# Optimization experiments

Hardware: AMD Instinct MI355X
Metric: run time of the kernel (lower is better)

Reference implementation:

```python
import functools
import jax, jax.numpy as jnp
from jax import lax
import numpy as np

D_MODEL = 2048
BATCH = 32
SEQ = 256
DEPTH = 4
DEC_BATCH = 2
DEC_SEQ = 1024
PAST_LEN = 512

GRID_W = 64
HEAD_DIM = 128
ATT_HEADS = 8
KV_HEADS = 2
Q_PER_KV = ATT_HEADS // KV_HEADS
ATT_DIM = ATT_HEADS * HEAD_DIM
KV_DIM = KV_HEADS * HEAD_DIM
WINDOW = 128
BLOCK = 128
ATT_SCALE = HEAD_DIM ** -0.5
ROPE_THETA = 10000.0
ROPE_FREQS = HEAD_DIM // 4
HG_HEADS = 8
HG_DK = 128
HG_DV = 128
HG_DIM = HG_HEADS * HG_DK
HG_VDIM = HG_HEADS * HG_DV
HG_CHUNK = 32
MIX_DIM = ATT_DIM + HG_VDIM
IN_DIM = ATT_DIM + 2 * KV_DIM + 3 * HG_DIM + 2 * HG_VDIM
D_FF = 4 * D_MODEL
LN_EPS = 1e-5
RMS_EPS = 1e-6
DEEPNORM_ALPHA = (2 * DEPTH) ** 0.25
DEEPNORM_BETA = (8 * DEPTH) ** -0.25
NEG_INF = -1e30
F32 = jnp.float32


def layer_norm(x, g, b):
    xf = x.astype(F32)
    xc = xf - jnp.mean(xf, -1, keepdims=True)
    var = jnp.mean(xc * xc, -1, keepdims=True)
    return (xc * lax.rsqrt(var + LN_EPS) * g.astype(F32) + b.astype(F32)).astype(x.dtype)


def rms_norm(x, g):
    xf = x.astype(F32)
    return (xf * lax.rsqrt(jnp.mean(xf * xf, -1, keepdims=True) + RMS_EPS) * g.astype(F32)).astype(x.dtype)


def modulation(c, w_mod_l, b_mod_l):
    return jnp.split(jax.nn.silu(c) @ w_mod_l + b_mod_l, 6, axis=-1)


def modulate(x, shift, scale):
    return x * (1 + scale) + shift


def split_in(z):
    cuts = np.cumsum([ATT_DIM, KV_DIM, KV_DIM, HG_DIM, HG_DIM, HG_DIM, HG_VDIM]).tolist()
    return jnp.split(z, cuts, axis=-1)


def axial_angles(n_tokens):
    rows = n_tokens // GRID_W
    row = jnp.repeat(jnp.arange(rows, dtype=F32), GRID_W)
    col = jnp.tile(jnp.arange(GRID_W, dtype=F32), rows)
    inv = ROPE_THETA ** (-jnp.arange(ROPE_FREQS, dtype=F32) / ROPE_FREQS)
    return row[:, None] * inv, col[:, None] * inv


def rope_axis(x, ang):
    cos = jnp.cos(ang).astype(x.dtype)[None, :, None, :]
    sin = jnp.sin(ang).astype(x.dtype)[None, :, None, :]
    x1, x2 = x[..., :ROPE_FREQS], x[..., ROPE_FREQS:]
    return jnp.concatenate([x1 * cos - x2 * sin, x1 * sin + x2 * cos], -1)


def axial_rope(x, ang_r, ang_c):
    half = HEAD_DIM // 2
    return jnp.concatenate([rope_axis(x[..., :half], ang_r), rope_axis(x[..., half:], ang_c)], -1)


def softmax_with_sink(s, sink):
    sk = sink.astype(F32).reshape(KV_HEADS, Q_PER_KV, 1, 1)
    m = jnp.maximum(jnp.max(s, -1, keepdims=True), sk)
    e = jnp.exp(s - m)
    return e / (jnp.sum(e, -1, keepdims=True) + jnp.exp(sk - m))


def context_attention(q, k, v, sink):
    B, T = q.shape[0], q.shape[1]
    nb = T // BLOCK
    qb = jnp.swapaxes(q.reshape(B, nb, BLOCK, KV_HEADS, Q_PER_KV, HEAD_DIM), 0, 1)

    def one_block(qblk):
        s = jnp.einsum('bqgrd,bkgd->bgrqk', qblk, k, preferred_element_type=F32) * ATT_SCALE
        p = softmax_with_sink(s, sink).astype(v.dtype)
        return jnp.einsum('bgrqk,bkgd->bqgrd', p, v)

    o = lax.map(one_block, qb)
    return jnp.swapaxes(o, 0, 1).reshape(B, T, ATT_DIM)


def latent_attention(q, k, v, sink, ang_r, ang_c, k_ctx, v_ctx):
    B, T = q.shape[0], q.shape[1]
    nb = T // BLOCK
    q = axial_rope(q, ang_r, ang_c)
    k = axial_rope(k, ang_r, ang_c)
    qb = q.reshape(B, nb, BLOCK, KV_HEADS, Q_PER_KV, HEAD_DIM)

    def neighbours(a):
        ap = jnp.pad(a, ((0, 0), (BLOCK, BLOCK), (0, 0), (0, 0))).reshape(B, nb + 2, BLOCK, KV_HEADS, HEAD_DIM)
        return jnp.concatenate([ap[:, :-2], ap[:, 1:-1], ap[:, 2:]], axis=2)

    kb, vb = neighbours(k), neighbours(v)
    qpos = jnp.arange(nb)[:, None] * BLOCK + jnp.arange(BLOCK)[None, :]
    kpos = jnp.arange(nb)[:, None] * BLOCK - BLOCK + jnp.arange(3 * BLOCK)[None, :]
    kp = kpos[:, None, :]
    valid = (kp >= 0) & (kp < T) & (jnp.abs(kp - qpos[:, :, None]) <= WINDOW)
    s_loc = jnp.einsum('bnqgrd,bnkgd->bngrqk', qb, kb, preferred_element_type=F32) * ATT_SCALE
    s_loc = jnp.where(valid[None, :, None, None], s_loc, NEG_INF)
    s_ctx = jnp.einsum('bnqgrd,bpgd->bngrqp', qb, k_ctx, preferred_element_type=F32) * ATT_SCALE
    p = softmax_with_sink(jnp.concatenate([s_loc, s_ctx], -1), sink).astype(v.dtype)
    o = (jnp.einsum('bngrqk,bnkgd->bnqgrd', p[..., :3 * BLOCK], vb)
         + jnp.einsum('bngrqp,bpgd->bnqgrd', p[..., 3 * BLOCK:], v_ctx))
    return o.reshape(B, T, ATT_DIM)


def hgrn_chunk_scan(q, k, v, log_f, s0):
    B, T, H, _ = q.shape
    n, C = T // HG_CHUNK, HG_CHUNK

    def chunks(a):
        return a.reshape(B, n, C, H, a.shape[-1]).astype(F32)

    qc, kc, vc = chunks(q), chunks(k), chunks(v)
    b = jnp.cumsum(chunks(log_f), axis=2)
    b_mid = b[:, :, C // 2 - 1:C // 2]
    b_last = b[:, :, C - 1:C]
    a = jnp.einsum('bnthk,bnshk->bnhts', qc * jnp.exp(b - b_mid), kc * jnp.exp(b_mid - b))
    a = jnp.where(jnp.tril(jnp.ones((C, C), bool)), a, 0.0)
    o_intra = jnp.einsum('bnhts,bnshv->bnthv', a, vc)
    decay = jnp.exp(b_last[:, :, 0])
    u = jnp.einsum('bnshk,bnshv->bnhkv', kc * jnp.exp(b_last - b), vc)

    def step(s, inp):
        d, uu = inp
        return d[..., None] * s + uu, s

    s_final, s_starts = lax.scan(step, s0.astype(F32), (jnp.moveaxis(decay, 1, 0), jnp.moveaxis(u, 1, 0)))
    o_inter = jnp.einsum('bnthk,bnhkv->bnthv', qc * jnp.exp(b), jnp.moveaxis(s_starts, 0, 1))
    o = (o_intra + o_inter).reshape(B, T, H, v.shape[-1])
    return o.astype(v.dtype), s_final.astype(v.dtype)


def hgrn_mixer(hq, hff, hfb, hi, hgt, lb_f, lb_b, norm_g, s_f0, s_b0):
    B, T, _ = hq.shape
    q = jax.nn.silu(hq).reshape(B, T, HG_HEADS, HG_DK)
    v = hi.reshape(B, T, HG_HEADS, HG_DV)

    def gates(z, lb):
        zf = z.reshape(B, T, HG_HEADS, HG_DK).astype(F32)
        lbh = lb.reshape(HG_HEADS, HG_DK)
        log_f = jnp.log(lbh + (1 - lbh) * jax.nn.sigmoid(zf))
        k = ((1 - lbh) * jax.nn.sigmoid(-zf)).astype(v.dtype)
        return log_f, k

    logf_f, k_f = gates(hff, lb_f)
    logf_b, k_b = gates(hfb, lb_b)
    o_f, s_f = hgrn_chunk_scan(q, k_f, v, logf_f, s_f0)
    flip = lambda a: jnp.flip(a, axis=1)
    o_b, s_b = hgrn_chunk_scan(flip(q), flip(k_b), flip(v), flip(logf_b), s_b0)
    o = rms_norm(o_f + flip(o_b), norm_g) * jax.nn.silu(hgt.reshape(B, T, HG_HEADS, HG_DV))
    return o.reshape(B, T, HG_VDIM), s_f, s_b


def lower_bounds(lb_logits):
    p = jax.nn.softmax(lb_logits.astype(F32), axis=0)
    cs = jnp.cumsum(p, axis=0)
    return cs - cs[0:1]


def sq_relu_mlp(h, w_up, w_down):
    return jnp.square(jax.nn.relu(h @ w_up)) @ w_down


def hybrid_layer(x, mods, w_in_l, sink_l, attn_g_l, lb_f_l, lb_b_l, hg_g_l, w_o_l, ln_g_l, ln_b_l,
                 w_up_l, w_down_l, s_f0, s_b0, attend):
    shift1, scale1, gate1, shift2, scale2, gate2 = mods
    B, T, _ = x.shape
    h = modulate(x, shift1, scale1)
    q, k, v, hq, hff, hfb, hi, hgt = split_in(h @ w_in_l)
    q = q.reshape(B, T, ATT_HEADS, HEAD_DIM)
    k = k.reshape(B, T, KV_HEADS, HEAD_DIM)
    v = v.reshape(B, T, KV_HEADS, HEAD_DIM)
    att = rms_norm(attend(q, k, v, sink_l), attn_g_l)
    hg, s_f, s_b = hgrn_mixer(hq, hff, hfb, hi, hgt, lb_f_l, lb_b_l, hg_g_l, s_f0, s_b0)
    mix = jnp.concatenate([att, hg], -1) @ w_o_l
    x = layer_norm(DEEPNORM_ALPHA * x + gate1 * mix, ln_g_l[0], ln_b_l[0])
    ffn = sq_relu_mlp(modulate(x, shift2, scale2), w_up_l, w_down_l)
    x = layer_norm(DEEPNORM_ALPHA * x + gate2 * ffn, ln_g_l[1], ln_b_l[1])
    return x, k, v, s_f, s_b


def setup_inputs(seed: int = 0) -> dict:
    key = jax.random.key(seed)
    ks = jax.random.split(key, 20)

    def nrm(k, shape, s):
        return jax.random.normal(k, shape, F32) * s

    return {
        'x_prompt': nrm(ks[0], (BATCH, SEQ, D_MODEL), 1.0),
        'x_sample': nrm(ks[1], (DEC_BATCH, DEC_SEQ, D_MODEL), 1.0),
        'cache_k': nrm(ks[2], (DEC_BATCH, DEPTH, PAST_LEN, KV_HEADS, HEAD_DIM), 1.0),
        'cache_v': nrm(ks[3], (DEC_BATCH, DEPTH, PAST_LEN, KV_HEADS, HEAD_DIM), 1.0),
        'state_hgrn_fwd': nrm(ks[4], (DEC_BATCH, DEPTH, HG_HEADS, HG_DK, HG_DV), 0.5),
        'state_hgrn_bwd': nrm(ks[5], (DEC_BATCH, DEPTH, HG_HEADS, HG_DK, HG_DV), 0.5),
        'c': nrm(ks[6], (DEC_BATCH, D_MODEL), 1.0),
        'c_ctx': nrm(ks[7], (D_MODEL,), 1.0),
        'w_mod': nrm(ks[8], (DEPTH, D_MODEL, 6 * D_MODEL), 0.5 * D_MODEL ** -0.5),
        'b_mod': nrm(ks[9], (DEPTH, 6 * D_MODEL), 0.02),
        'w_in': nrm(ks[10], (DEPTH, D_MODEL, IN_DIM), D_MODEL ** -0.5),
        'attn_sink': nrm(ks[11], (DEPTH, ATT_HEADS), 0.5),
        'attn_norm_g': 1.0 + nrm(ks[12], (DEPTH, ATT_DIM), 0.02),
        'hg_lb_logits': nrm(ks[13], (2, DEPTH, HG_DIM), 0.5),
        'hg_norm_g': 1.0 + nrm(ks[14], (DEPTH, HG_DV), 0.02),
        'w_o': nrm(ks[15], (DEPTH, MIX_DIM, D_MODEL), MIX_DIM ** -0.5 * DEEPNORM_BETA),
        'ln_g': 1.0 + nrm(ks[16], (DEPTH, 2, D_MODEL), 0.02),
        'ln_b': nrm(ks[17], (DEPTH, 2, D_MODEL), 0.02),
        'w_up': nrm(ks[18], (DEPTH, D_MODEL, D_FF), D_MODEL ** -0.5),
        'w_down': nrm(ks[19], (DEPTH, D_FF, D_MODEL), D_FF ** -0.5 * DEEPNORM_BETA),
    }


def reference(x_prompt, x_sample, cache_k, cache_v, state_hgrn_fwd, state_hgrn_bwd, c, c_ctx,
              w_mod, b_mod, w_in, attn_sink, attn_norm_g, hg_lb_logits, hg_norm_g, w_o, ln_g, ln_b,
              w_up, w_down):
    lb_fwd = lower_bounds(hg_lb_logits[0]).astype(x_prompt.dtype)
    lb_bwd = lower_bounds(hg_lb_logits[1]).astype(x_prompt.dtype)
    Bp = x_prompt.shape[0]
    Ts = x_sample.shape[1]
    ang_r, ang_c = axial_angles(Ts)
    zero_state = jnp.zeros((Bp, HG_HEADS, HG_DK, HG_DV), x_prompt.dtype)
    xp, xs = x_prompt, x_sample
    new_k, new_v, new_sf, new_sb = [], [], [], []
    for l in range(DEPTH):
        mods_ctx = modulation(c_ctx, w_mod[l], b_mod[l])
        xp, k_c, v_c, s_f, s_b = hybrid_layer(
            xp, mods_ctx, w_in[l], attn_sink[l], attn_norm_g[l], lb_fwd[l], lb_bwd[l], hg_norm_g[l],
            w_o[l], ln_g[l], ln_b[l], w_up[l], w_down[l], zero_state, zero_state, context_attention)
        new_k.append(k_c)
        new_v.append(v_c)
        new_sf.append(s_f)
# ... rest of the reference not shown
```

## Files before the change

kernel.hip:

```cpp
#include <hip/hip_runtime.h>
#include <cstdio>
#include <cstdint>
namespace pg8 {
#define PG8_LAS __attribute__((address_space(3)))
typedef unsigned short bf16_t;
typedef short bf16x8 __attribute__((ext_vector_type(8)));
typedef float f32x4 __attribute__((ext_vector_type(4)));
typedef unsigned u32x4 __attribute__((ext_vector_type(4)));
constexpr int BM = 256, BK = 64, HALF = 128, HTB = HALF * BK * 2  , STAGE_BYTES = 8 * HTB, NXCD = 8, WGM = 8;

__host__ __device__ __forceinline__ int lds_byte(int r, int c) { const int st = (r >> 4) * 2 + (c >> 5), rr = r & 15, cc = c & 31, ob = rr * 64 + cc * 2; return st * 1024 + (ob ^ (((ob >> 9) & 1) << 5)); }
__host__ __device__ __forceinline__ void stage_rc(int b, int& R, int& C) { const int st = b / 1024, sb = b % 1024, swz = sb ^ (((sb >> 9) & 1) << 5); R = (st >> 1) * 16 + swz / 64; C = (st & 1) * 32 + (swz % 64) / 2; }
__host__ __device__ __forceinline__ int perm32(int rho) { const int n = rho >> 4, i = rho & 15; return 8 * (i >> 2) + 4 * n + (i & 3); }

struct Unit { int pm, pn, ks; };
struct Gemm { const bf16_t* A; const bf16_t* Bt; int M, N, K, ld; size_t ksA, ksB; };

struct StaticOrder {
    int nM, nN, nwg, G, c;
    __host__ __device__ void init(int M, int N, int G_, int c_) { nM = M / BM; nN = N / BM; nwg = nM * nN; G = G_; c = c_; }
    __host__ __device__ bool next(int i, Unit& u) const {
        const long L = (long)i * G + c; if (L >= nwg) return false;
        int wgid = (int)L; { const int q = nwg / NXCD, r = nwg % NXCD, xcd = wgid % NXCD, off = wgid / NXCD; wgid = (xcd < r ? xcd * (q + 1) : r * (q + 1) + (xcd - r) * q) + off; }
        const int nig = WGM * nN, gid = wgid / nig, fm = gid * WGM, gsz = (nM - fm) < WGM ? (nM - fm) : WGM;
// ... 455 lines not shown
}
#define XB_TMO      128
#define XB_XCNT(j)  (256  + 64 * (j))
#define XB_XSUB(j)  (1280 + 64 * (j))
#define XB_XGEN(j)  (2304 + 64 * (j))
#define XB_TOP      3328
#define XB_TOPGEN   3392
#define XCD_BAR_WORDS 3456
#define XB_SPIN_CAP (1u << 18)
__device__ __forceinline__ unsigned xb_ld(unsigned* p)              { return __hip_atomic_load(p, __ATOMIC_RELAXED, __HIP_MEMORY_SCOPE_AGENT); }
__device__ __forceinline__ unsigned xb_add(unsigned* p, unsigned v) { return __hip_atomic_fetch_add(p, v, __ATOMIC_RELAXED, __HIP_MEMORY_SCOPE_AGENT); }
__device__ __forceinline__ unsigned xb_xcc_id() { return (unsigned)__builtin_amdgcn_s_getreg((3 << 11) | 20) & 0xFu; }
#define XB_SPIN(cond, bar) do { unsigned _sp = 0; while (cond) { __builtin_amdgcn_s_sleep(1); \
    if ((++_sp & 255u) == 0u) { if (xb_ld(&(bar)[XB_TMO])) break; if (_sp > XB_SPIN_CAP) { atomicAdd(&(bar)[XB_TMO], 1u); break; } } } } while (0)
struct XcdBarrier { unsigned* bar; unsigned x; volatile LAS unsigned* st; };
__device__ __forceinline__ XcdBarrier xcd_barrier_post(unsigned* bar, volatile LAS unsigned* st) {
    XcdBarrier b; b.bar = bar; b.x = xb_xcc_id(); b.st = st;
    if (threadIdx.x == 0) (void)xb_add(&bar[XB_XCNT(b.x)], 1u);
    return b;
}
__device__ __forceinline__ void xcd_barrier_complete(unsigned* bar, unsigned x, unsigned& nloc, unsigned& nx) {
    const unsigned G = gridDim.x * gridDim.y * gridDim.z;
    unsigned sum, cnt, mine, sp = 0u;
    for (;;) {
        sum = 0u; cnt = 0u; mine = 0u;
#pragma unroll
        for (unsigned j = 0; j < 16; ++j) { const unsigned c = xb_ld(&bar[XB_XCNT(j)]); sum += c; cnt += (c > 0u) ? 1u : 0u; mine = (j == x) ? c : mine; }
        if (sum == G) break;
        __builtin_amdgcn_s_sleep(1);
        if ((++sp & 255u) == 0u) { if (xb_ld(&bar[XB_TMO])) break; if (sp > XB_SPIN_CAP) { atomicAdd(&bar[XB_TMO], 1u); break; } }
    }
    nloc = mine > 0u ? mine : 1u; nx = cnt > 0u ? cnt : 1u;
}
__device__ __forceinline__ void xcd_barrier(const XcdBarrier& b) {
    asm volatile("s_waitcnt vmcnt(0)" ::: "memory");
    __syncthreads();
    if (threadIdx.x == 0) {
        unsigned* bar = b.bar;
        __builtin_amdgcn_s_waitcnt(0);
        unsigned nloc = b.st[0], nx = b.st[1];
        if (nloc == 0u) { xcd_barrier_complete(bar, b.x, nloc, nx); b.st[0] = nloc; b.st[1] = nx; }
        const unsigned old = xb_add(&bar[XB_XSUB(b.x)], 1u);
        const unsigned gen = old / nloc;
        if (old + 1u == (gen + 1u) * nloc) {
            __builtin_amdgcn_fence(__ATOMIC_RELEASE, "agent");
            asm volatile("s_waitcnt vmcnt(0)" ::: "memory");
            const unsigned og = xb_add(&bar[XB_TOP], 1u);
            const unsigned tg = og / nx;
            if (og + 1u == (tg + 1u) * nx) xb_add(&bar[XB_TOPGEN], 1u);
            else XB_SPIN(xb_ld(&bar[XB_TOPGEN]) == tg, bar);
            __builtin_amdgcn_fence(__ATOMIC_ACQUIRE, "agent");
            xb_add(&bar[XB_XGEN(b.x)], 1u);
            asm volatile("s_waitcnt vmcnt(0)" ::: "memory");
        } else {
            XB_SPIN(xb_ld(&bar[XB_XGEN(b.x)]) == gen, bar);
            __builtin_amdgcn_fence(__ATOMIC_ACQUIRE, "agent");
            asm volatile("s_waitcnt vmcnt(0)" ::: "memory");
        }
    }
    __syncthreads();
}

struct Args { const float* in[20]; float* out; unsigned char* ws; };
typedef const __attribute__((address_space(4))) Args* KArgs;
#define GIN(i) ((const float*)(const GAS float*)(A->in[i]))
struct Frame { LAS unsigned char* lds; unsigned* ctl; unsigned char* ws; float* out; int tid, lane, wave, vcu, G; };

__device__ __forceinline__ float wave_sum(float v) {
#pragma unroll
    for (int o = 1; o < 64; o <<= 1) v += __shfl_xor(v, o);
    return v;
}
__device__ __forceinline__ float wave_max(float v) {
#pragma unroll
    for (int o = 1; o < 64; o <<= 1) v = fmaxf(v, __shfl_xor(v, o));
    return v;
}

__host__ __device__ __forceinline__ int rope_col(int d) { return (d & 64) | ((d & 31) << 1) | ((d >> 5) & 1); }
template <bool QKPERM>
__device__ __forceinline__ void p0_transpose_item(const float* W, int K, int N, bf16* WT, LAS float* scr, int item, int lane) {
    const int nblk = N / 32, kb = item / nblk, nb = item % nblk, k0 = 64 * kb, n0 = 32 * nb;
    float v[32];
#pragma unroll
    for (int i = 0; i < 32; ++i) { const int kk = 2 * i + (lane >> 5); v[i] = W[(size_t)(k0 + kk) * N + n0 + (lane & 31)]; }
#pragma unroll
    for (int i = 0; i < 32; ++i) { const int kk = 2 * i + (lane >> 5); scr[kk * 33 + (lane & 31)] = v[i]; }
    LDS_WAIT(); asm volatile("" ::: "memory");
    const int c = lane & 7;
#pragma unroll
    for (int j = 0; j < 4; ++j) { const int n = (lane >> 3) + 8 * j; const LAS float* s = scr + (8 * c) * 33 + n;
        v4u o; o.x = pk2(s[0 * 33], s[1 * 33]); o.y = pk2(s[2 * 33], s[3 * 33]); o.z = pk2(s[4 * 33], s[5 * 33]); o.w = pk2(s[6 * 33], s[7 * 33]);
        int nr = n0 + n; if (QKPERM && nr < 1280) nr = (nr & ~127) | rope_col(nr & 127);
        *(GAS v4u*)(WT + (size_t)nr * K + k0 + 8 * c) = o; }
    LDS_WAIT(); asm volatile("" ::: "memory");
}

__device__ __forceinline__ void mods_item(const Frame& F, KArgs A, const LAS float* sil, int mi) {
    const int l = mi / 96, cb = mi % 96; const int c4 = (F.lane & 31) * 4, kh = F.lane >> 5;
    const float* W = GIN(8) + (size_t)l * 2048 * 12288 + cb * 128 + c4;
    f32x4 a0 = {0.f, 0.f, 0.f, 0.f}, a1 = a0, a2 = a0;
    const float* Wp = W + (size_t)kh * 12288;
    for (int i0 = 0; i0 < 1024; i0 += 16) {
        f32x4 w[16];
#pragma unroll
        for (int j = 0; j < 16; ++j) w[j] = *(const f32x4*)(Wp + (size_t)(2 * j) * 12288);
        Wp += (size_t)32 * 12288;
#pragma unroll
        for (int j = 0; j < 16; ++j) { const int k = 2 * (i0 + j) + kh; a0 += sil[k] * w[j]; a1 += sil[2048 + k] * w[j]; a2 += sil[4096 + k] * w[j]; }
    }
#pragma unroll
    for (int e = 0; e < 4; ++e) { a0[e] += __shfl_xor(a0[e], 32); a1[e] += __shfl_xor(a1[e], 32); a2[e] += __shfl_xor(a2[e], 32); }
    if (F.lane < 32) {
        const f32x4 bias = *(const f32x4*)(GIN(9) + l * 12288 + cb * 128 + c4);
        float* M = (float*)(F.ws + WS_MODS) + (size_t)(l * 3) * 12288 + cb * 128 + c4;
        *(f32x4*)(M) = a0 + bias; *(f32x4*)(M + 12288) = a1 + bias; *(f32x4*)(M + 2 * 12288) = a2 + bias;
    }
}

__device__ __forceinline__ void p0_prologue(const Frame& F, KArgs A) {
    LAS float* sil = (LAS float*)(F.lds + 73728);
    for (int e = F.tid; e < 3 * 2048; e += 512) { const int j = e >> 11, k = e & 2047; const float c = (j == 0) ? GIN(7)[k] : GIN(6)[(j - 1) * 2048 + k]; sil[e] = c / (1.f + __expf(-c)); }
    __syncthreads();
    for (int mi = F.vcu + F.G * F.wave; mi < 384; mi += F.G * 8) mods_item(F, A, sil, mi);
    if (blockIdx.x == 0) {
        float* rope = (float*)(F.ws + WS_ROPE);
        for (int e = F.tid; e < 80 * 32; e += 512) { const int p = e >> 5, i = e & 31; const int pos = p < 16 ? p : p - 16;
            const float inv = exp2f(-(float)i * (13.287712379549449f / 32.f)); const float ang = (float)pos * inv;
            rope[2 * e] = cosf(ang); rope[2 * e + 1] = sinf(ang); }
        float* LB = (float*)(F.ws + WS_LB);
        for (int e = F.tid; e < 2048; e += 512) { const int dir = e >> 10, j = e & 1023; const float* lg = GIN(13) + (size_t)dir * 4096 + j;
            const float x0 = lg[0], x1 = lg[1024], x2 = lg[2048], x3 = lg[3072]; const float m = fmaxf(fmaxf(x0, x1), fmaxf(x2, x3));
            const float e0 = expf(x0 - m), e1 = expf(x1 - m), e2 = expf(x2 - m), e3 = expf(x3 - m); const float is = 1.f / (e0 + e1 + e2 + e3);
            float* o = LB + (size_t)dir * 4096 + j; o[0] = 0.f; o[1024] = e1 * is; o[2048] = (e1 + e2) * is; o[3072] = (e1 + e2 + e3) * is; }
    }
    {
        const int gt = F.vcu * 512 + F.tid, NGT = F.G * 512;
        for (int i = gt; i < 2 * 131072; i += NGT) { const bool isk = i < 131072; const int j = isk ? i : i - 131072; const float* src = (isk ? GIN(2) : GIN(3)) + (size_t)j * 8;
            const f32x4 x0 = *(const f32x4*)src, x1 = *(const f32x4*)(src + 4);
            if (isk) {
                bf16* dst = (bf16*)(F.ws + WS_CKB) + (((size_t)j * 8) & ~(size_t)127) + rope_col((j * 8) & 127);
                dst[0] = (bf16)f2bf(x0[0]); dst[2] = (bf16)f2bf(x0[1]); dst[4] = (bf16)f2bf(x0[2]); dst[6] = (bf16)f2bf(x0[3]);
                dst[8] = (bf16)f2bf(x1[0]); dst[10] = (bf16)f2bf(x1[1]); dst[12] = (bf16)f2bf(x1[2]); dst[14] = (bf16)f2bf(x1[3]);
            } else { v4u o; o.x = pk2(x0[0], x0[1]); o.y = pk2(x0[2], x0[3]); o.z = pk2(x1[0], x1[1]); o.w = pk2(x1[2], x1[3]); *(v4u*)((bf16*)(F.ws + WS_CVB) + (size_t)j * 8) = o; } }
    }
    LAS float* scr = (LAS float*)(F.lds + F.wave * 8704);
    const int gw = F.vcu * 8 + F.wave, NGW = F.G * 8;
    constexpr int I_IN = 32 * 208, I_O = 32 * 64, I_UP = 32 * 256, I_DN = 128 * 64, I_L = I_IN + I_O + I_UP + I_DN;
    for (int it = gw; it < 4 * I_L; it += NGW) {
        const int l = it / I_L; int r = it % I_L;
        if (r < I_IN) { p0_transpose_item<true>(GIN(10) + (size_t)l * 2048 * 6656, 2048, 6656, (bf16*)(F.ws + WS_WIN) + (size_t)l * 6656 * 2048, scr, r, F.lane); continue; } r -= I_IN;
        if (r < I_O) { p0_transpose_item<false>(GIN(15) + (size_t)l * 2048 * 2048, 2048, 2048, (bf16*)(F.ws + WS_WO) + (size_t)l * 2048 * 2048, scr, r, F.lane); continue; } r -= I_O;
        if (r < I_UP) { p0_transpose_item<false>(GIN(18) + (size_t)l * 2048 * 8192, 2048, 8192, (bf16*)(F.ws + WS_WUP) + (size_t)l * 8192 * 2048, scr, r, F.lane); continue; } r -= I_UP;
        { const int kb = r >> 6, nb = r & 63, ks = kb >> 5;
          p0_transpose_item<false>(GIN(19) + ((size_t)l * 8192 + (size_t)ks * 2048) * 2048, 2048, 2048, (bf16*)(F.ws + WS_WDN) + ((size_t)l * 4 + ks) * 2048 * 2048, scr, (kb & 31) * 64 + nb, F.lane); }
    }
}

__device__ __forceinline__ int cond_of_row(int r) { return r < NPR ? 0 : 1 + ((r - NPR) >> 10); }

__device__ __forceinline__ void modulate0_phase(const Frame& F, KArgs A) {
    const int gw = F.vcu * 8 + F.wave, NGW = F.G * 8; const float* MODS = (const float*)(F.ws + WS_MODS); bf16* H = (bf16*)(F.ws + WS_H);
    for (int r = gw; r < MT; r += NGW) {
        const float* xr = r < NPR ? GIN(0) + (size_t)r * DM : GIN(1) + (size_t)(r - NPR) * DM; const float* md = MODS + (size_t)cond_of_row(r) * 12288;
#pragma unroll
        for (int j = 0; j < 8; ++j) { const int c = (F.lane + 64 * j) * 4; const f32x4 x = *(const f32x4*)(xr + c), sc = *(const f32x4*)(md + 2048 + c), sh = *(const f32x4*)(md + c);
            const f32x4 h = x * (1.f + sc) + sh; v2u o; o.x = pk2(h[0], h[1]); o.y = pk2(h[2], h[3]); *(v2u*)(H + (size_t)r * DM + c) = o; }
    }
}

__device__ __forceinline__ void ln_phase(const Frame& F, KArgs A, int l, int which, int r_begin, int r_end, int gw, int NGW) {
    const float* MODS = (const float*)(F.ws + WS_MODS); bf16* H = (bf16*)(F.ws + WS_H);
    const float* Y = (const float*)(F.ws + WS_Y); const bool last = (which == 1 && l == 3); float* X = last ? F.out : (float*)(F.ws + WS_X);
    const float* lg = GIN(16) + (size_t)(l * 2 + which) * DM; const float* lb = GIN(17) + (size_t)(l * 2 + which) * DM;
    for (int r = r_begin + gw; r < r_end; r += NGW) {
        const float* yr = (which == 1 ? (const float*)(F.ws + WS_X) : Y) + (size_t)r * DM; f32x4 v[8]; float s = 0.f;
#pragma unroll
        for (int j = 0; j < 8; ++j) { v[j] = *(const f32x4*)(yr + (F.lane + 64 * j) * 4);
            if (which == 1) {
                v[j] = v[j] * DN_ALPHA;
                const bf16* sl = (const bf16*)(F.ws + WS_SL) + (size_t)r * DM + (F.lane + 64 * j) * 4;
#pragma unroll
                for (int k = 0; k < 4; ++k) { const v2u w = *(const v2u*)(sl + (size_t)k * MT * DM); v[j][0] += bflo(w.x); v[j][1] += bfhi(w.x); v[j][2] += bflo(w.y); v[j][3] += bfhi(w.y); } }
            s += (v[j][0] + v[j][1]) + (v[j][2] + v[j][3]); }
        const float mean = wave_sum(s) * (1.f / DM); float s2 = 0.f;
#pragma unroll
        for (int j = 0; j < 8; ++j) { v[j] = v[j] - mean; s2 += (v[j][0] * v[j][0] + v[j][1] * v[j][1]) + (v[j][2] * v[j][2] + v[j][3] * v[j][3]); }
        const float rstd = 1.f / sqrtf(wave_sum(s2) * (1.f / DM) + LN_EPS);
        const int cond = cond_of_row(r);
        const float* msc = which == 0 ? MODS + (size_t)(l * 3 + cond) * 12288 + 8192 : MODS + (size_t)((l + 1) * 3 + cond) * 12288 + 2048;
        const float* msh = which == 0 ? MODS + (size_t)(l * 3 + cond) * 12288 + 6144 : MODS + (size_t)((l + 1) * 3 + cond) * 12288;
#pragma unroll
        for (int j = 0; j < 8; ++j) { const int c = (F.lane + 64 * j) * 4; const f32x4 g = *(const f32x4*)(lg + c), b = *(const f32x4*)(lb + c);
            const f32x4 x = v[j] * rstd * g + b; *(f32x4*)(X + (size_t)r * DM + c) = x;
            if (!last) { const f32x4 sc = *(const f32x4*)(msc + c), sh = *(const f32x4*)(msh + c); const f32x4 h = x * (1.f + sc) + sh;
                v2u o; o.x = pk2(h[0], h[1]); o.y = pk2(h[2], h[3]); *(v2u*)(H + (size_t)r * DM + c) = o; } }
    }
}

namespace pg8 {
__device__ __forceinline__ void tile_of(int wgid, int nM, int nN, int& pm, int& pn) {
    const int nig = WGM * nN, gid = wgid / nig, fm = gid * WGM, gsz = (nM - fm) < WGM ? (nM - fm) : WGM;
    pm = fm + ((wgid % nig) % gsz); pn = (wgid % nig) / gsz;
}
struct InOrder {
    int G, c;
    __device__ __forceinline__ bool next(int i, Unit& u) const {
        const int L = i * G + c; if (L >= 1024) return false;
        const int wgid = (L & 7) * 128 + (L >> 3);
        if (wgid < 880) tile_of(wgid, 40, 22, u.pm, u.pn); else { tile_of(wgid - 880, 36, 4, u.pm, u.pn); u.pn += 22; }
        u.ks = 0; return true;
    }
    __device__ __forceinline__ void a_ready(const Unit&) const {}
    __device__ __forceinline__ void done(const Unit&) const {}
};
struct OneUnit {
    int pm, pn;
    __device__ __forceinline__ bool next(int i, Unit& u) const { if (i) return false; u.pm = pm; u.pn = pn; u.ks = 0; return true; }
    __device__ __forceinline__ void a_ready(const Unit&) const {}
    __device__ __forceinline__ void done(const Unit&) const {}
};
struct SplitOrder : StaticOrder {
    __device__ __forceinline__ bool next(int i, Unit& u) const { if (!StaticOrder::next(i, u)) return false; u.ks = u.pn >> 3; u.pn &= 7; return true; }
};
struct EpiIn {
    static constexpr bool PERM = true, AFTER_DRAIN = false;
    bf16_t *Q, *KB, *VB, *HQ, *HI, *HG; float *ZF, *ZB, *outK, *outV; const float* rope;
    __device__ __forceinline__ void operator()(const f32x4 (&acc)[2][2][4][2], const Unit& u, int wr, int wc, int fr, int fq) const {
        const int pn = u.pn, rbase = u.pm * BM + wr * 64 + fr, cl = wc * 32 + 8 * fq;
        if (pn >= 10 && pn < 18) {
            float* dst = (pn < 14 ? ZF + (pn - 10) * 256 : ZB + (pn - 14) * 256) + cl;
#pragma unroll
            for (int ai = 0; ai < 2; ++ai)
#pragma unroll
                for (int m = 0; m < 4; ++m) { float* rowp = dst + (size_t)(rbase + ai * HALF + m * 16) * 1024;
#pragma unroll
                    for (int bj = 0; bj < 2; ++bj) { *(f32x4*)(rowp + bj * HALF) = acc[ai][bj][m][0]; *(f32x4*)(rowp + bj * HALF + 4) = acc[ai][bj][m][1]; } }
        } else {
            bf16_t* dst; int ld = 1024; bool act = false; float* of = nullptr;
            if (pn < 4) dst = Q + pn * 256;
            else if (pn == 4) { dst = KB; ld = 256; of = outK; }
            else if (pn == 5) { dst = VB; ld = 256; of = outV; }
            else if (pn < 10) { dst = HQ + (pn - 6) * 256; act = true; }
            else if (pn < 22) dst = HI + (pn - 18) * 256;
            else { dst = HG + (pn - 22) * 256; act = true; }
            if (u.pm >= 32) of = nullptr;
            const bool qk = pn <= 4, rot = qk && u.pm >= 32; const int half = wc >> 1, i0 = (wc & 1) * 16 + 4 * fq;
#pragma unroll
            for (int ai = 0; ai < 2; ++ai)
#pragma unroll
                for (int m = 0; m < 4; ++m) { const int row = rbase + ai * HALF + m * 16; bf16_t* rowp = dst + (size_t)row * ld + cl;
#pragma unroll
                    for (int bj = 0; bj < 2; ++bj) { f32x4 v0 = acc[ai][bj][m][0], v1 = acc[ai][bj][m][1];
                        if (rot) { const int t = (row - 8192) & 1023; const int p = half ? 16 + (t & 63) : (t >> 6); const float* rp = rope + (size_t)(p * 32 + i0) * 2;
                            const f32x4 r0 = *(const f32x4*)rp, r1 = *(const f32x4*)(rp + 4);
                            v0 = (f32x4){v0[0] * r0[0] - v0[1] * r0[1], v0[0] * r0[1] + v0[1] * r0[0], v0[2] * r0[2] - v0[3] * r0[3], v0[2] * r0[3] + v0[3] * r0[2]};
                            v1 = (f32x4){v1[0] * r1[0] - v1[1] * r1[1], v1[0] * r1[1] + v1[1] * r1[0], v1[2] * r1[2] - v1[3] * r1[3], v1[2] * r1[3] + v1[3] * r1[2]}; }
                        if (of) { float* op = of + (size_t)u.pm * 262144 + (size_t)(row - u.pm * BM) * 256 + bj * HALF;
                            if (pn == 4) { op += half * 64 + i0; *(f32x4*)op = (f32x4){v0[0], v0[2], v1[0], v1[2]}; *(f32x4*)(op + 32) = (f32x4){v0[1], v0[3], v1[1], v1[3]}; }
                            else { op += cl; *(f32x4*)op = v0; *(f32x4*)(op + 4) = v1; } }
                        if (act) {
#pragma unroll
                            for (int e = 0; e < 4; ++e) { v0[e] = siluf(v0[e]); v1[e] = siluf(v1[e]); } }
                        u32x4 w; w.x = cvt_pk_bf16(v0[0], v0[1]); w.y = cvt_pk_bf16(v0[2], v0[3]); w.z = cvt_pk_bf16(v1[0], v1[1]); w.w = cvt_pk_bf16(v1[2], v1[3]);
                        *(u32x4*)(rowp + bj * HALF) = w; } }
        }
    }
};
struct EpiRes {
    static constexpr bool PERM = false, AFTER_DRAIN = false;
    const float* xp; const float* xs; float* Y; const float* gate0;
    __device__ __forceinline__ void operator()(const f32x4 (&acc)[2][2][4][2], const Unit& u, int wr, int wc, int fr, int fq) const {
        const int cond = u.pm < 32 ? 0 : 1 + ((u.pm - 32) >> 2); const float* gate = gate0 + (size_t)cond * 12288;
        const int col0 = u.pn * BM + wc * 32 + 4 * fq; const int r0 = u.pm * BM + wr * 64 + fr;
        const float* __restrict__ xb = (u.pm < 32 ? xp + (size_t)r0 * 2048 : xs + (size_t)(r0 - 8192) * 2048) + col0; float* __restrict__ yb = Y + (size_t)r0 * 2048 + col0;
        f32x4 gv[2][2];
#pragma unroll
        for (int bj = 0; bj < 2; ++bj)
#pragma unroll
            for (int n = 0; n < 2; ++n) gv[bj][n] = *(const f32x4*)(gate + col0 + bj * HALF + n * 16);
        f32x4 xc[2][2], xn[2][2];
#pragma unroll
        for (int bj = 0; bj < 2; ++bj)
#pragma unroll
            for (int n = 0; n < 2; ++n) xc[bj][n] = *(const f32x4*)(xb + bj * HALF + n * 16);
#pragma unroll
        for (int it = 0; it < 8; ++it) { const int ai = it >> 2, m = it & 3; const size_t ro = (size_t)(ai * HALF + m * 16) * 2048;
            if (it < 7) { const int ai2 = (it + 1) >> 2, m2 = (it + 1) & 3; const size_t rn = (size_t)(ai2 * HALF + m2 * 16) * 2048;
#pragma unroll
                for (int bj = 0; bj < 2; ++bj)
#pragma unroll
                    for (int n = 0; n < 2; ++n) xn[bj][n] = *(const f32x4*)(xb + rn + bj * HALF + n * 16); }
#pragma unroll
            for (int bj = 0; bj < 2; ++bj)
#pragma unroll
                for (int n = 0; n < 2; ++n) { *(f32x4*)(yb + ro + bj * HALF + n * 16) = DN_ALPHA * xc[bj][n] + gv[bj][n] * acc[ai][bj][m][n]; xc[bj][n] = xn[bj][n]; } }
    }
};
struct EpiDown {
    static constexpr bool PERM = true, AFTER_DRAIN = false;
    bf16_t* SL; const float* gate0;
    __device__ __forceinline__ void operator()(const f32x4 (&acc)[2][2][4][2], const Unit& u, int wr, int wc, int fr, int fq) const {
        const int cond = u.pm < 32 ? 0 : 1 + ((u.pm - 32) >> 2); const float* gate = gate0 + (size_t)cond * 12288;
        const int col0 = u.pn * BM + wc * 32 + 8 * fq; const int r0 = u.pm * BM + wr * 64 + fr;
        f32x4 gv[2][2];
#pragma unroll
        for (int bj = 0; bj < 2; ++bj)
#pragma unroll
            for (int n = 0; n < 2; ++n) gv[bj][n] = *(const f32x4*)(gate + col0 + bj * HALF + n * 4);
        bf16_t* sl = SL + (size_t)u.ks * MT * 2048;
#pragma unroll
        for (int ai = 0; ai < 2; ++ai)
#pragma unroll
            for (int m = 0; m < 4; ++m) { bf16_t* sr = sl + (size_t)(r0 + ai * HALF + m * 16) * 2048 + col0;
#pragma unroll
                for (int bj = 0; bj < 2; ++bj) { const f32x4 v0 = gv[bj][0] * acc[ai][bj][m][0], v1 = gv[bj][1] * acc[ai][bj][m][1];
                    u32x4 w; w.x = cvt_pk_bf16(v0[0], v0[1]); w.y = cvt_pk_bf16(v0[2], v0[3]); w.z = cvt_pk_bf16(v1[0], v1[1]); w.w = cvt_pk_bf16(v1[2], v1[3]);
                    *(u32x4*)(sr + bj * HALF) = w; } }
    }
};
struct EpiUp {
    static constexpr bool PERM = true, AFTER_DRAIN = false;
    bf16_t* O;
    __device__ __forceinline__ void operator()(const f32x4 (&acc)[2][2][4][2], const Unit& u, int wr, int wc, int fr, int fq) const {
        const int row0 = u.pm * BM + wr * 64 + fr, col0 = (u.pn & 7) * BM + wc * 32 + 8 * fq;
        bf16_t* Ob = O + (size_t)(u.pn >> 3) * MT * 2048;
#pragma unroll
        for (int ai = 0; ai < 2; ++ai)
#pragma unroll
            for (int m = 0; m < 4; ++m) { bf16_t* rowp = Ob + (size_t)(row0 + ai * HALF + m * 16) * 2048 + col0;
#pragma unroll
                for (int bj = 0; bj < 2; ++bj) { f32x4 v0 = acc[ai][bj][m][0], v1 = acc[ai][bj][m][1];
#pragma unroll
                    for (int e = 0; e < 4; ++e) { const float a = fmaxf(v0[e], 0.f), b = fmaxf(v1[e], 0.f); v0[e] = a * a; v1[e] = b * b; }
                    u32x4 w; w.x = cvt_pk_bf16(v0[0], v0[1]); w.y = cvt_pk_bf16(v0[2], v0[3]); w.z = cvt_pk_bf16(v1[0], v1[1]); w.w = cvt_pk_bf16(v1[2], v1[3]);
                    *(u32x4*)(rowp + bj * HALF) = w; } }
    }
};
}

__device__ __forceinline__ void attn_task(const Frame& F, KArgs A, int l, int task, char* lds_gen) {
    const att::bf16* QB = (const att::bf16*)(F.ws + WS_QB); const att::bf16* KB = (const att::bf16*)(F.ws + WS_KB); const att::bf16* VB = (const att::bf16*)(F.ws + WS_VB);
    att::bf16* ATT = (att::bf16*)(F.ws + WS_ATT);
    const bool lat = task < 64;
    int h, row0, q0, kstart, nloc, sb = 0;
    if (lat) { sb = task >> 5; h = (task >> 2) & 7; const int qb = task & 3; row0 = NPR + sb * 1024; q0 = qb * 256;
        kstart = q0 - 128 < 0 ? 0 : q0 - 128; const int kend = q0 + 384 > 1024 ? 1024 : q0 + 384; nloc = (kend - kstart) >> 6; }
    else { const int t2 = task - 64; h = t2 & 7; row0 = (t2 >> 3) * 256; q0 = 0; kstart = 0; nloc = 4; }
    const int g = h >> 2;
    const size_t coff = (size_t)((sb * 4 + l) * 512) * 256 + g * 128;
    const att::bf16* Kl = KB + (size_t)(row0 + kstart) * 256 + g * 128; const att::bf16* Vl = VB + (size_t)(row0 + kstart) * 256 + g * 128;
    const att::bf16* Kc = lat ? (const att::bf16*)(F.ws + WS_CKB) + coff : Kl; const att::bf16* Vc = lat ? (const att::bf16*)(F.ws + WS_CVB) + coff : Vl;
    const float sink = GIN(11)[l * 8 + h];
    att::attn_body(QB + (size_t)(row0 + q0) * 1024 + h * 128, Kl, Vl, Kc, Vc, lat ? nloc + 8 : 4, nloc, lat, kstart, q0, sink * 1.4426950408889634f,
                   ATT + (size_t)(row0 + q0) * 1024 + h * 128, lds_gen, F.tid);
}

__device__ __forceinline__ void hgrn_task(const Frame& F, KArgs A, int l, int u) {
    const bool samp = u < 32; const int v = samp ? u : u - 32; const int bidx = v >> 4, h = (v >> 1) & 7, dir = v & 1; const int T = samp ? 1024 : 256; const int row0 = samp ? NPR + bidx * 1024 : bidx * 256;
    const float* LB = (const float*)(F.ws + WS_LB); const size_t soff = ((size_t)((bidx * 4 + l) * 8 + h)) * 16384;
    hg::hgrn_body(F.lds, F.tid, F.wave, (const float*)(F.ws + (dir ? WS_ZB : WS_ZF)), (const hg::bf16*)(F.ws + WS_HQ), (const hg::bf16*)(F.ws + WS_HI),
                  (hg::bf16*)(F.ws + (dir ? WS_OB : WS_OF)), LB + (size_t)(dir * 4 + l) * 1024 + h * 128,
                  samp ? (dir ? GIN(5) : GIN(4)) + soff : nullptr, samp ? nullptr : F.out + (dir ? OUT_SB : OUT_SF) + soff, row0, T, h * 128, dir);
}

__device__ __forceinline__ void mix_phase(const Frame& F, KArgs A, int l) {
    const int gw = F.vcu * 8 + F.wave, NGW = F.G * 8; bf16* MIX = (bf16*)(F.ws + WS_MIX);
    const bf16* ATT = (const bf16*)(F.ws + WS_ATT); const bf16* OFp = (const bf16*)(F.ws + WS_OF); const bf16* OBp = (const bf16*)(F.ws + WS_OB); const bf16* HG = (const bf16*)(F.ws + WS_HG);
    const float* ag = GIN(12) + (size_t)l * 1024 + F.lane * 16; const float* hgn = GIN(14) + (size_t)l * 128 + (F.lane & 7) * 16;
#define UNPK8(W_, o) do { const v4u w_ = (W_); o[0] = (f32x4){bflo(w_.x), bfhi(w_.x), bflo(w_.y), bfhi(w_.y)}; o[1] = (f32x4){bflo(w_.z), bfhi(w_.z), bflo(w_.w), bfhi(w_.w)}; } while (0)
    for (int r = gw; r < MT; r += NGW) {
        const size_t ro = (size_t)r * 1024 + F.lane * 16;
        f32x4 a[4]; float ss = 0.f;
        { const v4u wA = *(const v4u*)(ATT + ro), wB = *(const v4u*)(ATT + ro + 8); UNPK8(wA, (a + 0)); UNPK8(wB, (a + 2)); }
#pragma unroll
        for (int j = 0; j < 4; ++j) ss += (a[j][0] * a[j][0] + a[j][1] * a[j][1]) + (a[j][2] * a[j][2] + a[j][3] * a[j][3]);
        const float rs = 1.f / sqrtf(wave_sum(ss) * (1.f / 1024.f) + RMS_EPS);
        v4u w0, w1;
        { const f32x4 g0 = *(const f32x4*)(ag), g1 = *(const f32x4*)(ag + 4), g2 = *(const f32x4*)(ag + 8), g3 = *(const f32x4*)(ag + 12);
          const f32x4 y0 = a[0] * rs * g0, y1 = a[1] * rs * g1, y2 = a[2] * rs * g2, y3 = a[3] * rs * g3;
          w0.x = pk2(y0[0], y0[1]); w0.y = pk2(y0[2], y0[3]); w0.z = pk2(y1[0], y1[1]); w0.w = pk2(y1[2], y1[3]);
          w1.x = pk2(y2[0], y2[1]); w1.y = pk2(y2[2], y2[3]); w1.z = pk2(y3[0], y3[1]); w1.w = pk2(y3[2], y3[3]); }
        *(v4u*)(MIX + (size_t)r * 2048 + F.lane * 16) = w0; *(v4u*)(MIX + (size_t)r * 2048 + F.lane * 16 + 8) = w1;
        float s2 = 0.f;
        { const v4u fA = *(const v4u*)(OFp + ro), fB = *(const v4u*)(OFp + ro + 8), bA = *(const v4u*)(OBp + ro), bB = *(const v4u*)(OBp + ro + 8);
          f32x4 t[4]; UNPK8(fA, (a + 0)); UNPK8(fB, (a + 2)); UNPK8(bA, (t + 0)); UNPK8(bB, (t + 2));
#pragma unroll
          for (int j = 0; j < 4; ++j) { a[j] += t[j]; s2 += (a[j][0] * a[j][0] + a[j][1] * a[j][1]) + (a[j][2] * a[j][2] + a[j][3] * a[j][3]); } }
        s2 += __shfl_xor(s2, 1); s2 += __shfl_xor(s2, 2); s2 += __shfl_xor(s2, 4);
        const float r2 = 1.f / sqrtf(s2 * (1.f / 128.f) + RMS_EPS);
        const v4u gA = *(const v4u*)(HG + ro), gB = *(const v4u*)(HG + ro + 8);
        { const f32x4 g0 = *(const f32x4*)(hgn), g1 = *(const f32x4*)(hgn + 4), g2 = *(const f32x4*)(hgn + 8), g3 = *(const f32x4*)(hgn + 12);
          f32x4 t[4]; UNPK8(gA, (t + 0)); UNPK8(gB, (t + 2));
          const f32x4 y0 = a[0] * r2 * g0 * t[0], y1 = a[1] * r2 * g1 * t[1], y2 = a[2] * r2 * g2 * t[2], y3 = a[3] * r2 * g3 * t[3];
          w0.x = pk2(y0[0], y0[1]); w0.y = pk2(y0[2], y0[3]); w0.z = pk2(y1[0], y1[1]); w0.w = pk2(y1[2], y1[3]);
          w1.x = pk2(y2[0], y2[1]); w1.y = pk2(y2[2], y2[3]); w1.z = pk2(y3[0], y3[1]); w1.w = pk2(y3[2], y3[3]); }
        *(v4u*)(MIX + (size_t)r * 2048 + 1024 + F.lane * 16) = w0; *(v4u*)(MIX + (size_t)r * 2048 + 1024 + F.lane * 16 + 8) = w1;
    }
#undef UNPK8
}

__global__ void __launch_bounds__(512, 2) fwd_kernel(Args A_byval) {
    KArgs A = (KArgs)__builtin_amdgcn_kernarg_segment_ptr();
    extern __shared__ __attribute__((aligned(16))) unsigned char lds_raw[];
    Frame F;
    F.lds = (LAS unsigned char*)lds_raw; F.ws = (unsigned char*)(GAS unsigned char*)A->ws; F.out = (float*)(GAS float*)A->out; F.ctl = (unsigned*)(F.ws + WS_CTL);
    F.tid = threadIdx.x; F.lane = F.tid & 63; F.wave = __builtin_amdgcn_readfirstlane(F.tid >> 6);
    F.G = gridDim.x; { const int bx = blockIdx.x; F.vcu = (F.G % 8 == 0) ? (bx % 8) * (F.G / 8) + bx / 8 : bx; }
    volatile LAS unsigned* MISC = (volatile LAS unsigned*)(F.lds + MISC_OFF);
    for (int u = F.tid; u < (LDS_BYTES - LDSCTL_OFF) / 4; u += 512) ((LAS unsigned*)(F.lds + LDSCTL_OFF))[u] = 0u;
    __syncthreads();
    (void)xcd_barrier_post(F.ctl + CW_BAR, MISC + 8);
#define PHASE_BEGIN() do { int t_o = threadIdx.x; asm volatile("" : "+v"(t_o)); F.tid = t_o; F.lane = t_o & 63; F.wave = __builtin_amdgcn_readfirstlane(t_o >> 6); } while (0)
#define GRID_BAR() do { unsigned char* w_ = F.ws; asm volatile("" : "+s"(w_)); XcdBarrier b_; b_.bar = (unsigned*)(w_ + WS_CTL) + CW_BAR; b_.x = xb_xcc_id(); b_.st = MISC + 8; xcd_barrier(b_); } while (0)
    unsigned char* ws = F.ws;
    using pg8::bf16_t;

    p0_prologue(F, A);
    GRID_BAR(); PHASE_BEGIN();
    modulate0_phase(F, A);
    GRID_BAR(); PHASE_BEGIN();

    for (int l = 0; l < 4; ++l) {
        { int t_o = threadIdx.x; asm volatile("" : "+v"(t_o)); F.tid = t_o; F.lane = t_o & 63; F.wave = __builtin_amdgcn_readfirstlane(t_o >> 6); asm volatile("" : "+s"(A)); ws = (unsigned char*)(GAS unsigned char*)A->ws; F.ws = ws; F.out = (float*)(GAS float*)A->out; F.ctl = (unsigned*)(ws + WS_CTL); }
        const float* MODS_L = (const float*)(ws + WS_MODS) + (size_t)l * 3 * 12288;
        { pg8::Gemm g{(const bf16_t*)(ws + WS_H), (const bf16_t*)(ws + WS_WIN) + (size_t)l * IN_DIM * DM, MT, IN_DIM, DM, DM, 0, 0}; pg8::InOrder S{F.G, (int)blockIdx.x};
          pg8::EpiIn E{(bf16_t*)(ws + WS_QB), (bf16_t*)(ws + WS_KB), (bf16_t*)(ws + WS_VB), (bf16_t*)(ws + WS_HQ), (bf16_t*)(ws + WS_HI), (bf16_t*)(ws + WS_HG),
                       (float*)(ws + WS_ZF), (float*)(ws + WS_ZB), F.out + OUT_CK + (size_t)l * 65536, F.out + OUT_CV + (size_t)l * 65536, (const float*)(ws + WS_ROPE)};
          pg8::gemm_phase<pg8::EpiIn, pg8::InOrder, true, true>(F.lds, g, S, E); }
        GRID_BAR(); PHASE_BEGIN();
        for (;;) {
            if (F.tid == 0) MISC[0] = atomicAdd(F.ctl + CW_Q + 64 * l, 1u);
            __syncthreads();
            const int u = (int)MISC[0];
            __syncthreads();
            if (u >= 880) break;
            PHASE_BEGIN();
            if (u < 16) {
                pg8::Gemm g{(const bf16_t*)(ws + WS_H), (const bf16_t*)(ws + WS_WIN) + (size_t)l * IN_DIM * DM, MT, IN_DIM, DM, DM, 0, 0}; pg8::OneUnit S1{36 + (u >> 2), 22 + (u & 3)};
                pg8::EpiIn E{(bf16_t*)(ws + WS_QB), (bf16_t*)(ws + WS_KB), (bf16_t*)(ws + WS_VB), (bf16_t*)(ws + WS_HQ), (bf16_t*)(ws + WS_HI), (bf16_t*)(ws + WS_HG),
                             (float*)(ws + WS_ZF), (float*)(ws + WS_ZB), F.out + OUT_CK + (size_t)l * 65536, F.out + OUT_CV + (size_t)l * 65536, (const float*)(ws + WS_ROPE)};
                pg8::gemm_phase<pg8::EpiIn, pg8::OneUnit, true, true>(F.lds, g, S1, E);
            }
            else if (u < 48) hgrn_task(F, A, l, u - 16); else if (u >= 112 && u < 624) hgrn_task(F, A, l, u - 80);
            else if (u >= 48 && u < 112) attn_task(F, A, l, u - 48, (char*)lds_raw); else if (u >= 624) attn_task(F, A, l, u - 560, (char*)lds_raw);
        }
        GRID_BAR(); PHASE_BEGIN();
        mix_phase(F, A, l);
        GRID_BAR(); PHASE_BEGIN();
        { pg8::Gemm g{(const bf16_t*)(ws + WS_MIX), (const bf16_t*)(ws + WS_WO) + (size_t)l * DM * DM, MT, DM, DM, DM, 0, 0};
          const float* xp = l == 0 ? GIN(0) : (const float*)(ws + WS_X); const float* xs = l == 0 ? GIN(1) : (const float*)(ws + WS_X) + (size_t)NPR * DM;
          pg8::EpiRes E{xp, xs, (float*)(ws + WS_Y), MODS_L + 4096};
          { pg8::StaticOrder S; S.init(NPR, DM, F.G, (int)blockIdx.x); pg8::gemm_phase<pg8::EpiRes, pg8::StaticOrder, true, true>(F.lds, g, S, E); }
          GRID_BAR(); PHASE_BEGIN();
          if (F.G >= 128) {
              if (blockIdx.x < 64) { pg8::OneUnit S1{32 + ((int)blockIdx.x >> 3), (int)blockIdx.x & 7}; pg8::gemm_phase<pg8::EpiRes, pg8::OneUnit, true, true>(F.lds, g, S1, E); }
              else ln_phase(F, A, l, 0, 0, NPR, ((int)blockIdx.x - 64) * 8 + F.wave, (F.G - 64) * 8);
          } else {
              for (int uu = (int)blockIdx.x; uu < 64; uu += F.G) { pg8::OneUnit S1{32 + (uu >> 3), uu & 7}; pg8::gemm_phase<pg8::EpiRes, pg8::OneUnit, true, true>(F.lds, g, S1, E); }
              ln_phase(F, A, l, 0, 0, NPR, F.vcu * 8 + F.wave, F.G * 8);
          }
        }
        GRID_BAR(); PHASE_BEGIN();
        ln_phase(F, A, l, 0, NPR, MT, F.vcu * 8 + F.wave, F.G * 8);
        GRID_BAR(); PHASE_BEGIN();
        { pg8::Gemm g{(const bf16_t*)(ws + WS_H), (const bf16_t*)(ws + WS_WUP) + (size_t)l * DFF * DM, MT, DFF, DM, DM, 0, 0}; pg8::StaticOrder S; S.init(MT, DFF, F.G, (int)blockIdx.x);
          pg8::EpiUp E{(bf16_t*)(ws + WS_ACT)};
          pg8::gemm_phase<pg8::EpiUp, pg8::StaticOrder, true, true>(F.lds, g, S, E); }
        GRID_BAR(); PHASE_BEGIN();
        { pg8::Gemm g{(const bf16_t*)(ws + WS_ACT), (const bf16_t*)(ws + WS_WDN) + (size_t)l * DM * DFF, MT, DM, 2048, 2048, (size_t)MT * 2048 * 2, (size_t)2048 * 2048 * 2}; pg8::SplitOrder S; S.init(MT, 8192, F.G, (int)blockIdx.x);
          pg8::EpiDown E{(bf16_t*)(ws + WS_SL), MODS_L + 10240};
          pg8::gemm_phase<pg8::EpiDown, pg8::SplitOrder, true, true>(F.lds, g, S, E); }
        GRID_BAR(); PHASE_BEGIN();
        ln_phase(F, A, l, 1, 0, MT, F.vcu * 8 + F.wave, F.G * 8);
        GRID_BAR(); PHASE_BEGIN();
    }
}

extern "C" void kernel_launch(void* const* d_in, const int* in_sizes, int n_in, void* d_out, int out_size, void* d_ws, size_t ws_size, hipStream_t stream) {
    static int grid = 0;
    if (grid == 0) {
        if (n_in != 20 || ws_size < WS_END) { fprintf(stderr, "kernel_launch: unexpected n_in %d / ws %zu\n", n_in, ws_size); grid = -1; return; }
        int dev = 0, cus = 0, per_cu = 0;
        if (hipGetDevice(&dev) != hipSuccess || hipDeviceGetAttribute(&cus, hipDeviceAttributeMultiprocessorCount, dev) != hipSuccess) { grid = -1; return; }
        if (hipFuncSetAttribute((const void*)fwd_kernel, hipFuncAttributeMaxDynamicSharedMemorySize, LDS_BYTES) != hipSuccess) { fprintf(stderr, "kernel_launch: hipFuncSetAttribute failed\n"); grid = -1; return; }
        if (hipOccupancyMaxActiveBlocksPerMultiprocessor(&per_cu, (const void*)fwd_kernel, 512, LDS_BYTES) != hipSuccess || per_cu < 1) fprintf(stderr, "kernel_launch: occupancy query says %d\n", per_cu);
        (void)hipGetLastError();
        grid = cus;
    }
    if (grid < 0) return;
    if (hipMemsetAsync((char*)d_ws + WS_CTL, 0, CTL_ZERO_BYTES, stream) != hipSuccess) return;
    Args a{};
    for (int i = 0; i < 20; ++i) a.in[i] = (const float*)d_in[i];
    a.out = (float*)d_out; a.ws = (unsigned char*)d_ws;
    hipLaunchKernelGGL(fwd_kernel, dim3(grid), dim3(512), LDS_BYTES, stream, a);
}
```

Measured before the change: 5.307 ms.

## Run down-projection unsplit for prompt rows, split-K only for latent rows

The MLP down-projection previously used split-K over four 2048-wide K slabs for all rows, writing bf16 partials that the post-MLP layernorm summed. Prompt rows now run a full-K GEMM with a fused residual/gate epilogue writing directly to Y, and only the latent rows (last 2048) keep split-K through a new tile order. The weight pre-transpose stores W_down as one contiguous K=8192 matrix instead of four slabs, and the layernorm reads slab partials only for latent rows. This removes partial-sum traffic for the large prompt block at the cost of less parallelism per tile and an imbalanced follow-on phase.

```diff
diff --git a/kernel.hip b/kernel.hip
--- a/kernel.hip
+++ b/kernel.hip
@@ -631,8 +631,7 @@
         if (r < I_IN) { p0_transpose_item<true>(GIN(10) + (size_t)l * 2048 * 6656, 2048, 6656, (bf16*)(F.ws + WS_WIN) + (size_t)l * 6656 * 2048, scr, r, F.lane); continue; } r -= I_IN;
         if (r < I_O) { p0_transpose_item<false>(GIN(15) + (size_t)l * 2048 * 2048, 2048, 2048, (bf16*)(F.ws + WS_WO) + (size_t)l * 2048 * 2048, scr, r, F.lane); continue; } r -= I_O;
         if (r < I_UP) { p0_transpose_item<false>(GIN(18) + (size_t)l * 2048 * 8192, 2048, 8192, (bf16*)(F.ws + WS_WUP) + (size_t)l * 8192 * 2048, scr, r, F.lane); continue; } r -= I_UP;
-        { const int kb = r >> 6, nb = r & 63, ks = kb >> 5;
-          p0_transpose_item<false>(GIN(19) + ((size_t)l * 8192 + (size_t)ks * 2048) * 2048, 2048, 2048, (bf16*)(F.ws + WS_WDN) + ((size_t)l * 4 + ks) * 2048 * 2048, scr, (kb & 31) * 64 + nb, F.lane); }
+        p0_transpose_item<false>(GIN(19) + (size_t)l * 8192 * 2048, 8192, 2048, (bf16*)(F.ws + WS_WDN) + (size_t)l * 2048 * 8192, scr, r, F.lane);
     }
 }
 
@@ -653,10 +652,11 @@
     const float* Y = (const float*)(F.ws + WS_Y); const bool last = (which == 1 && l == 3); float* X = last ? F.out : (float*)(F.ws + WS_X);
     const float* lg = GIN(16) + (size_t)(l * 2 + which) * DM; const float* lb = GIN(17) + (size_t)(l * 2 + which) * DM;
     for (int r = r_begin + gw; r < r_end; r += NGW) {
-        const float* yr = (which == 1 ? (const float*)(F.ws + WS_X) : Y) + (size_t)r * DM; f32x4 v[8]; float s = 0.f;
+        const bool slabs = which == 1 && r >= NPR;
+        const float* yr = (slabs ? (const float*)(F.ws + WS_X) : Y) + (size_t)r * DM; f32x4 v[8]; float s = 0.f;
 #pragma unroll
         for (int j = 0; j < 8; ++j) { v[j] = *(const f32x4*)(yr + (F.lane + 64 * j) * 4);
-            if (which == 1) {
+            if (slabs) {
                 v[j] = v[j] * DN_ALPHA;
                 const bf16* sl = (const bf16*)(F.ws + WS_SL) + (size_t)r * DM + (F.lane + 64 * j) * 4;
 #pragma unroll
@@ -699,8 +699,14 @@
     __device__ __forceinline__ void a_ready(const Unit&) const {}
     __device__ __forceinline__ void done(const Unit&) const {}
 };
-struct SplitOrder : StaticOrder {
-    __device__ __forceinline__ bool next(int i, Unit& u) const { if (!StaticOrder::next(i, u)) return false; u.ks = u.pn >> 3; u.pn &= 7; return true; }
+struct LatSplitOrder {
+    int G, c;
+    __device__ __forceinline__ bool next(int i, Unit& u) const {
+        const int L = i * G + c; if (L >= 256) return false;
+        const int id = (L & 7) * 32 + (L >> 3); u.pm = 32 + (id >> 5); u.pn = (id & 31) >> 2; u.ks = id & 3; return true;
+    }
+    __device__ __forceinline__ void a_ready(const Unit&) const {}
+    __device__ __forceinline__ void done(const Unit&) const {}
 };
 struct EpiIn {
     static constexpr bool PERM = true, AFTER_DRAIN = false;
@@ -802,12 +808,11 @@
     static constexpr bool PERM = true, AFTER_DRAIN = false;
     bf16_t* O;
     __device__ __forceinline__ void operator()(const f32x4 (&acc)[2][2][4][2], const Unit& u, int wr, int wc, int fr, int fq) const {
-        const int row0 = u.pm * BM + wr * 64 + fr, col0 = (u.pn & 7) * BM + wc * 32 + 8 * fq;
-        bf16_t* Ob = O + (size_t)(u.pn >> 3) * MT * 2048;
+        const int row0 = u.pm * BM + wr * 64 + fr, col0 = u.pn * BM + wc * 32 + 8 * fq;
 #pragma unroll
         for (int ai = 0; ai < 2; ++ai)
 #pragma unroll
-            for (int m = 0; m < 4; ++m) { bf16_t* rowp = Ob + (size_t)(row0 + ai * HALF + m * 16) * 2048 + col0;
+            for (int m = 0; m < 4; ++m) { bf16_t* rowp = O + (size_t)(row0 + ai * HALF + m * 16) * 8192 + col0;
 #pragma unroll
                 for (int bj = 0; bj < 2; ++bj) { f32x4 v0 = acc[ai][bj][m][0], v1 = acc[ai][bj][m][1];
 #pragma unroll
@@ -947,9 +952,13 @@
           pg8::EpiUp E{(bf16_t*)(ws + WS_ACT)};
           pg8::gemm_phase<pg8::EpiUp, pg8::StaticOrder, true, true>(F.lds, g, S, E); }
         GRID_BAR(); PHASE_BEGIN();
-        { pg8::Gemm g{(const bf16_t*)(ws + WS_ACT), (const bf16_t*)(ws + WS_WDN) + (size_t)l * DM * DFF, MT, DM, 2048, 2048, (size_t)MT * 2048 * 2, (size_t)2048 * 2048 * 2}; pg8::SplitOrder S; S.init(MT, 8192, F.G, (int)blockIdx.x);
+        { pg8::Gemm g{(const bf16_t*)(ws + WS_ACT), (const bf16_t*)(ws + WS_WDN) + (size_t)l * DM * DFF, NPR, DM, DFF, DFF, 0, 0}; pg8::StaticOrder S; S.init(NPR, DM, F.G, (int)blockIdx.x);
+          pg8::EpiRes E{(const float*)(ws + WS_X), (const float*)(ws + WS_X) + (size_t)NPR * DM, (float*)(ws + WS_Y), MODS_L + 10240};
+          pg8::gemm_phase<pg8::EpiRes, pg8::StaticOrder, true, true>(F.lds, g, S, E); }
+        PHASE_BEGIN();
+        { pg8::Gemm g{(const bf16_t*)(ws + WS_ACT), (const bf16_t*)(ws + WS_WDN) + (size_t)l * DM * DFF, MT, DM, 2048, DFF, (size_t)2048 * 2, (size_t)2048 * 2}; pg8::LatSplitOrder S{F.G, (int)blockIdx.x};
           pg8::EpiDown E{(bf16_t*)(ws + WS_SL), MODS_L + 10240};
-          pg8::gemm_phase<pg8::EpiDown, pg8::SplitOrder, true, true>(F.lds, g, S, E); }
+          pg8::gemm_phase<pg8::EpiDown, pg8::LatSplitOrder, true, true>(F.lds, g, S, E); }
         GRID_BAR(); PHASE_BEGIN();
         ln_phase(F, A, l, 1, 0, MT, F.vcu * 8 + F.wave, F.G * 8);
         GRID_BAR(); PHASE_BEGIN();
```

Measured after the change: 5.214 ms. About the same (-1.8%).
